# Performance work log

Hardware: AMD Instinct MI355X
Metric: run time of the kernel (lower is better)

## Reference

```python
"""Hybrid bidirectional encoder trunk: DEPTH layers with parallel head groups (Hymba-style).

Each layer: RMSNorm -> one combined input projection whose columns are partitioned among
three token mixers (head groups), all reading the same normalised input:
  A: windowed grouped-query attention (+-128 tokens) with a learned per-head sink logit and a
     T5 relative-position bias shared by all layers, computed in banded 128-query blocks;
  B: 2-D neighbourhood attention over the token grid (min(8,ROWS) x 16 clamped window), keys /
     values gathered per query row-block, learned per-head 2-D relative-position bias;
  C: grouped-query attention with per-head RMS-normalised q/k and 2-D axial rotary positions,
     swept in 128-query blocks over all positions.
Group outputs are RMS-normalised per group, concatenated and sent through one output
projection, added to the residual; then RMSNorm -> squared-ReLU MLP -> residual add.
Final RMSNorm.

Inputs:  x (BATCH, SEQ, D_MODEL) float32 plus per-layer parameters (stacked on a DEPTH axis).
Output:  (BATCH, SEQ, D_MODEL).
"""
import math
import jax, jax.numpy as jnp
from jax import lax
import numpy as np

D_MODEL = 2048
BATCH = 2
SEQ = 8192
DEPTH = 4

HEAD_DIM = 64
N_MIX_HEADS = D_MODEL // HEAD_DIM
A_HEADS = N_MIX_HEADS // 4
A_KV_HEADS = A_HEADS // 4
B_HEADS = N_MIX_HEADS // 4
C_HEADS = N_MIX_HEADS - A_HEADS - B_HEADS
C_KV_HEADS = C_HEADS // 4
A_W = A_HEADS * HEAD_DIM
A_KV_W = A_KV_HEADS * HEAD_DIM
B_W = B_HEADS * HEAD_DIM
C_W = C_HEADS * HEAD_DIM
C_KV_W = C_KV_HEADS * HEAD_DIM
MIX_WIDTH = A_W + B_W + C_W
IN_SIZES = [A_W, A_KV_W, A_KV_W, B_W, B_W, B_W, C_W, C_KV_W, C_KV_W]
IN_WIDTH = sum(IN_SIZES)
IN_SPLITS = [int(v) for v in np.cumsum(IN_SIZES)[:-1]]

WINDOW = 128
A_BLOCK = 128
T5_BUCKETS = 32
T5_MAX_DIST = 128
GRID_W = 64
NA_ROWS_MAX = 8
NA_COLS = 16
NA_QCOLS = 16
C_BLOCK = 128
ROPE_THETA = 10000.0
D_FF = 4 * D_MODEL
EPS = 1e-6
MASK_VALUE = -1e30


def rmsnorm(x, g):
    xf = x.astype(jnp.float32)
    y = xf * lax.rsqrt(jnp.mean(xf * xf, axis=-1, keepdims=True) + EPS)
    return (y * g.astype(jnp.float32)).astype(x.dtype)


def t5_bucket(rel):
    """Bidirectional T5 bucket of rel = key_pos - query_pos (int32 array)."""
    nb = T5_BUCKETS // 2
    max_exact = nb // 2
    base = jnp.where(rel > 0, nb, 0)
    n = jnp.abs(rel)
    nf = jnp.maximum(n, 1).astype(jnp.float32)
    large = max_exact + (jnp.log(nf / max_exact) / math.log(T5_MAX_DIST / max_exact)
                         * (nb - max_exact)).astype(jnp.int32)
    large = jnp.minimum(large, nb - 1)
    return base + jnp.where(n < max_exact, n, large)


def window_attention(q, k, v, sink, t5_table):
    """q (B,S,A_HEADS,Dh); k,v (B,S,A_KV_HEADS,Dh); sink (A_HEADS,); t5_table (T5_BUCKETS,A_HEADS)."""
    bsz, s_len = q.shape[0], q.shape[1]
    nb = s_len // A_BLOCK
    grp = A_HEADS // A_KV_HEADS
    qb = q.reshape(bsz, nb, A_BLOCK, A_KV_HEADS, grp, HEAD_DIM)

    def kv_blocks(t):
        tp = jnp.pad(t, ((0, 0), (A_BLOCK, A_BLOCK), (0, 0), (0, 0)))
        parts = [tp[:, o:o + s_len].reshape(bsz, nb, A_BLOCK, A_KV_HEADS, HEAD_DIM)
                 for o in (0, A_BLOCK, 2 * A_BLOCK)]
        return jnp.concatenate(parts, axis=2)

    kb, vb = kv_blocks(k), kv_blocks(v)
    qi = jnp.arange(A_BLOCK)[:, None]
    kj = jnp.arange(3 * A_BLOCK)[None, :]
    rel = kj - A_BLOCK - qi
    bias = t5_table[t5_bucket(rel)]
    bias = bias.transpose(2, 0, 1).reshape(A_KV_HEADS, grp, A_BLOCK, 3 * A_BLOCK).astype(jnp.float32)
    key_pos = jnp.arange(nb)[:, None] * A_BLOCK - A_BLOCK + jnp.arange(3 * A_BLOCK)[None, :]
    valid = ((jnp.abs(rel) <= WINDOW)[None]
             & ((key_pos >= 0) & (key_pos < s_len))[:, None, :])
    scale = HEAD_DIM ** -0.5
    s = jnp.einsum('bnqgrd,bnkgd->bngrqk', qb, kb).astype(jnp.float32) * scale + bias
    s = jnp.where(valid[None, :, None, None], s, MASK_VALUE)
    sink_l = jnp.broadcast_to(sink.astype(jnp.float32).reshape(1, 1, A_KV_HEADS, grp, 1, 1),
                              s.shape[:-1] + (1,))
    p = jax.nn.softmax(jnp.concatenate([s, sink_l], axis=-1), axis=-1)[..., :-1]
    o = jnp.einsum('bngrqk,bnkgd->bnqgrd', p.astype(v.dtype), vb)
    return o.reshape(bsz, s_len, A_W)


def neighborhood_attention(q, k, v, rpb):
    """q,k,v (B,S,B_HEADS,Dh); rpb (B_HEADS, 2*NA_ROWS_MAX-1, 2*NA_COLS-1)."""
    bsz, s_len = q.shape[0], q.shape[1]
    rows = s_len // GRID_W
    kr = min(NA_ROWS_MAX, rows)
    ncb = GRID_W // NA_QCOLS
    kbw = min(GRID_W, NA_COLS + NA_QCOLS)
    q5 = q.reshape(bsz, rows, GRID_W, B_HEADS, HEAD_DIM)
    k5 = k.reshape(bsz, rows, GRID_W, B_HEADS, HEAD_DIM)
    v5 = v.reshape(bsz, rows, GRID_W, B_HEADS, HEAD_DIM)
    r = jnp.arange(rows)
    row_start = jnp.clip(r - kr // 2, 0, rows - kr)
    row_idx = row_start[:, None] + jnp.arange(kr)[None, :]
    dr_idx = row_idx - r[:, None] + (NA_ROWS_MAX - 1)
    c = jnp.arange(GRID_W).reshape(ncb, NA_QCOLS)
    col_start = jnp.clip(c - NA_COLS // 2, 0, GRID_W - NA_COLS)
    kblk_start = jnp.clip(jnp.arange(ncb) * NA_QCOLS - NA_COLS // 2, 0, GRID_W - kbw)
    kcols = kblk_start[:, None] + jnp.arange(kbw)[None, :]
    kc = kcols[:, None, :]
    cs = col_start[:, :, None]
    col_valid = (kc >= cs) & (kc < cs + NA_COLS)
    dc_idx = jnp.clip(kc - c[:, :, None] + NA_COLS - 1, 0, 2 * NA_COLS - 2)
    scale = HEAD_DIM ** -0.5

    def row_block(args):
        q_r, ridx, dridx = args
        kg = k5[:, ridx][:, :, kcols]
        vg = v5[:, ridx][:, :, kcols]
        qg = q_r.reshape(bsz, ncb, NA_QCOLS, B_HEADS, HEAD_DIM)
        s = jnp.einsum('bmqhd,bimjhd->bmhqij', qg, kg).astype(jnp.float32) * scale
        bias = rpb[:, dridx][:, :, dc_idx]
        s = s + bias.transpose(2, 0, 3, 1, 4).astype(jnp.float32)[None]
        s = jnp.where(col_valid[None, :, None, :, None, :], s, MASK_VALUE)
        p = jax.nn.softmax(s.reshape(bsz, ncb, B_HEADS, NA_QCOLS, kr * kbw), axis=-1)
        p = p.reshape(s.shape).astype(v.dtype)
        o = jnp.einsum('bmhqij,bimjhd->bmqhd', p, vg)
        return o.reshape(bsz, GRID_W, B_HEADS, HEAD_DIM)

    o = lax.map(row_block, (q5.transpose(1, 0, 2, 3, 4), row_idx, dr_idx))
    return o.transpose(1, 0, 2, 3, 4).reshape(bsz, s_len, B_W)


def rope_axis(x, ang):
    """x (B,S,H,dp); ang (S, dp/2): rotate-half rotary on one grid axis."""
    x1, x2 = jnp.split(x, 2, axis=-1)
    cos = jnp.cos(ang)[None, :, None, :]
    sin = jnp.sin(ang)[None, :, None, :]
    return jnp.concatenate([x1 * cos - x2 * sin, x2 * cos + x1 * sin], axis=-1).astype(x.dtype)


def axial_rope(x, ang_row, ang_col):
    x_row, x_col = jnp.split(x, 2, axis=-1)
    return jnp.concatenate([rope_axis(x_row, ang_row), rope_axis(x_col, ang_col)], axis=-1)


def axial_global_attention(q, k, v, q_gain, k_gain):
    """q (B,S,C_HEADS,Dh); k,v (B,S,C_KV_HEADS,Dh); bidirectional, 128-query blocks."""
    bsz, s_len = q.shape[0], q.shape[1]
    grp = C_HEADS // C_KV_HEADS
    t = jnp.arange(s_len)
    row = (t // GRID_W).astype(jnp.float32)
    col = (t % GRID_W).astype(jnp.float32)
    axis_dim = HEAD_DIM // 2
    freqs = ROPE_THETA ** (-jnp.arange(0, axis_dim, 2, dtype=jnp.float32) / axis_dim)
    ang_row = row[:, None] * freqs[None, :]
    ang_col = col[:, None] * freqs[None, :]
    q = axial_rope(rmsnorm(q, q_gain), ang_row, ang_col)
    k = axial_rope(rmsnorm(k, k_gain), ang_row, ang_col)
    nb = s_len // C_BLOCK
    qb = q.reshape(bsz, nb, C_BLOCK, C_KV_HEADS, grp, HEAD_DIM).transpose(1, 0, 2, 3, 4, 5)
    scale = HEAD_DIM ** -0.5

    def block(q_blk):
        s = jnp.einsum('bqgrd,bkgd->bgrqk', q_blk, k).astype(jnp.float32) * scale
        p = jax.nn.softmax(s, axis=-1).astype(v.dtype)
        return jnp.einsum('bgrqk,bkgd->bqgrd', p, v)

    o = lax.map(block, qb)
    return o.transpose(1, 0, 2, 3, 4, 5).reshape(bsz, s_len, C_W)


def setup_inputs(seed: int = 0) -> dict:
    key = jax.random.key(seed)
    ks = jax.random.split(key, 16)
    f32 = jnp.float32

    def nrm(k, shape, scale):
        return jax.random.normal(k, shape, f32) * scale

    return {
        "x": nrm(ks[0], (BATCH, SEQ, D_MODEL), 1.0),
        "norm_mix": 1.0 + nrm(ks[1], (DEPTH, D_MODEL), 0.02),
        "w_in": nrm(ks[2], (DEPTH, D_MODEL, IN_WIDTH), D_MODEL ** -0.5),
        "a_sink": nrm(ks[3], (DEPTH, A_HEADS), 0.5),
        "t5_table": nrm(ks[4], (T5_BUCKETS, A_HEADS), 0.5),
        "b_rpb": nrm(ks[5], (DEPTH, B_HEADS, 2 * NA_ROWS_MAX - 1, 2 * NA_COLS - 1), 0.5),
        "c_q_gain": 1.0 + nrm(ks[6], (DEPTH, HEAD_DIM), 0.02),
        "c_k_gain": 1.0 + nrm(ks[7], (DEPTH, HEAD_DIM), 0.02),
        "out_gain_a": 1.0 + nrm(ks[8], (DEPTH, A_W), 0.02),
        "out_gain_b": 1.0 + nrm(ks[9], (DEPTH, B_W), 0.02),
        "out_gain_c": 1.0 + nrm(ks[10], (DEPTH, C_W), 0.02),
        "w_o": nrm(ks[11], (DEPTH, MIX_WIDTH, D_MODEL), MIX_WIDTH ** -0.5),
        "norm_mlp": 1.0 + nrm(ks[12], (DEPTH, D_MODEL), 0.02),
        "w_up": nrm(ks[13], (DEPTH, D_MODEL, D_FF), D_MODEL ** -0.5),
        "w_down": nrm(ks[14], (DEPTH, D_FF, D_MODEL), D_FF ** -0.5),
        "norm_final": 1.0 + nrm(ks[15], (D_MODEL,), 0.02),
    }


def reference(x, norm_mix, w_in, a_sink, t5_table, b_rpb, c_q_gain, c_k_gain,
              out_gain_a, out_gain_b, out_gain_c, w_o, norm_mlp, w_up, w_down, norm_final):
    bsz, s_len = x.shape[0], x.shape[1]
    for l in range(DEPTH):
        h = rmsnorm(x, norm_mix[l])
        proj = jnp.einsum('bsd,de->bse', h, w_in[l])
        qa, ka, va, qb, kb, vb, qc, kc, vc = jnp.split(proj, IN_SPLITS, axis=-1)
        oa = window_attention(qa.reshape(bsz, s_len, A_HEADS, HEAD_DIM),
                              ka.reshape(bsz, s_len, A_KV_HEADS, HEAD_DIM),
                              va.reshape(bsz, s_len, A_KV_HEADS, HEAD_DIM),
                              a_sink[l], t5_table)
        ob = neighborhood_attention(qb.reshape(bsz, s_len, B_HEADS, HEAD_DIM),
                                    kb.reshape(bsz, s_len, B_HEADS, HEAD_DIM),
                                    vb.reshape(bsz, s_len, B_HEADS, HEAD_DIM),
                                    b_rpb[l])
        oc = axial_global_attention(qc.reshape(bsz, s_len, C_HEADS, HEAD_DIM),
                                    kc.reshape(bsz, s_len, C_KV_HEADS, HEAD_DIM),
                                    vc.reshape(bsz, s_len, C_KV_HEADS, HEAD_DIM),
                                    c_q_gain[l], c_k_gain[l])
        mix = jnp.concatenate([rmsnorm(oa, out_gain_a[l]),
                               rmsnorm(ob, out_gain_b[l]),
                               rmsnorm(oc, out_gain_c[l])], axis=-1)
        x = x + jnp.einsum('bse,ed->bsd', mix, w_o[l])
        h = rmsnorm(x, norm_mlp[l])
        u = jax.nn.relu(jnp.einsum('bsd,df->bsf', h, w_up[l]))
        x = x + jnp.einsum('bsf,fd->bsd', u * u, w_down[l])
    return rmsnorm(x, norm_final)
```

## Files before the change

kernel.hip:

```cpp
#include <hip/hip_runtime.h>
#include <hip/hip_cooperative_groups.h>
#include <cstdio>
#include <cstdint>
namespace cg = cooperative_groups;
namespace pg8 {
#define PG8_LAS __attribute__((address_space(3)))
typedef unsigned short bf16_t;
typedef short bf16x8 __attribute__((ext_vector_type(8)));
typedef float f32x4 __attribute__((ext_vector_type(4)));
typedef unsigned u32x4 __attribute__((ext_vector_type(4)));
constexpr int BM = 256, BK = 64, HALF = 128, HTB = HALF * BK * 2  , STAGE_BYTES = 8 * HTB, NXCD = 8, WGM = 8;

__host__ __device__ __forceinline__ int lds_byte(int r, int c) { const int st = (r >> 4) * 2 + (c >> 5), rr = r & 15, cc = c & 31, ob = rr * 64 + cc * 2; return st * 1024 + (ob ^ (((ob >> 9) & 1) << 5)); }
__host__ __device__ __forceinline__ void stage_rc(int b, int& R, int& C) { const int st = b / 1024, sb = b % 1024, swz = sb ^ (((sb >> 9) & 1) << 5); R = (st >> 1) * 16 + swz / 64; C = (st & 1) * 32 + (swz % 64) / 2; }
__host__ __device__ __forceinline__ int perm32(int rho) { const int n = rho >> 4, i = rho & 15; return 8 * (i >> 2) + 4 * n + (i & 3); }

struct Unit { int pm, pn; };
struct Gemm { const bf16_t* A; const bf16_t* Bt; int M, N, K; };

struct StaticOrder {
    int nM, nN, nwg, G, c;
    __host__ __device__ void init(int M, int N, int G_, int c_) { nM = M / BM; nN = N / BM; nwg = nM * nN; G = G_; c = c_; }
    __host__ __device__ bool next(int i, Unit& u) const {
        const long L = (long)i * G + c; if (L >= nwg) return false;
        int wgid = (int)L; { const int q = nwg / NXCD, r = nwg % NXCD, xcd = wgid % NXCD, off = wgid / NXCD; wgid = (xcd < r ? xcd * (q + 1) : r * (q + 1) + (xcd - r) * q) + off; }
        const int nig = WGM * nN, gid = wgid / nig, fm = gid * WGM, gsz = (nM - fm) < WGM ? (nM - fm) : WGM;
        u.pm = fm + ((wgid % nig) % gsz); u.pn = (wgid % nig) / gsz; return true;
    }
    __device__ __forceinline__ void a_ready(const Unit&) const {}
    __device__ __forceinline__ void done(const Unit&) const {}
};

typedef float f32x2_t __attribute__((ext_vector_type(2))); typedef __bf16 bf16x2_t __attribute__((ext_vector_type(2)));
__device__ __forceinline__ unsigned cvt_pk_bf16(float lo, float hi) { f32x2_t v = {lo, hi}; bf16x2_t b = __builtin_convertvector(v, bf16x2_t); return __builtin_bit_cast(unsigned, b); }

template <int ACT  > struct EpiBf16 {
    static constexpr bool PERM = true, AFTER_DRAIN = false;
    bf16_t* O; int ldc; const PG8_LAS float* rstab;
    __device__ __forceinline__ void operator()(const f32x4 (&acc)[2][2][4][2], const Unit& u, int wr, int wc, int fr, int fq, int ui) const {
        const int row0 = u.pm * BM + wr * 64 + fr; const int col0 = u.pn * BM + 64 * wc + 8 * fq;
#pragma unroll
        for (int ai = 0; ai < 2; ++ai)
#pragma unroll
            for (int m = 0; m < 4; ++m) { const int row = row0 + ai * HALF + m * 16; bf16_t* rowp = O + (size_t)row * ldc + col0;
                const float rs = rstab[ui * 256 + wr * 64 + fr + ai * HALF + m * 16];
#pragma unroll
                for (int bj = 0; bj < 2; ++bj) { f32x4 v0 = acc[ai][bj][m][0] * rs, v1 = acc[ai][bj][m][1] * rs;
                    if (ACT == 2) {
#pragma unroll
                        for (int e = 0; e < 4; ++e) { const float a = fmaxf(v0[e], 0.f), b = fmaxf(v1[e], 0.f); v0[e] = a * a; v1[e] = b * b; } }
                    u32x4 w; w.x = cvt_pk_bf16(v0[0], v0[1]); w.y = cvt_pk_bf16(v0[2], v0[3]); w.z = cvt_pk_bf16(v1[0], v1[1]); w.w = cvt_pk_bf16(v1[2], v1[3]);
                    *(u32x4*)(rowp + 32 * bj) = w; } }
    }
};
struct EpiInProj {
    static constexpr bool PERM = true, AFTER_DRAIN = false;
    bf16_t* O; bf16_t* VT; const PG8_LAS float* rstab; const float* qgain; const float* kgain;
    __device__ __forceinline__ void operator()(const f32x4 (&acc)[2][2][4][2], const Unit& u, int wr, int wc, int fr, int fq, int ui) const {
        constexpr int LDC = 3840, SEQL = 8192;
        const int pn = u.pn, row0 = u.pm * BM + wr * 64 + fr, colh = pn * BM + 64 * wc;
        int mode = 0, vslot = 0;
        if (pn >= 9 && pn <= 12) mode = 1; else if (pn == 13) mode = 2; else if (pn == 14) { mode = 3; vslot = 10 + wc; }
        else if (pn == 7 || pn == 8) { mode = 3; vslot = 2 + 4 * (pn - 7) + wc; } else if (pn == 2 && wc >= 2) { mode = 3; vslot = wc - 2; }
        if (mode == 0) {
#pragma unroll
            for (int ai = 0; ai < 2; ++ai)
#pragma unroll
                for (int m = 0; m < 4; ++m) { const int row = row0 + ai * HALF + m * 16; bf16_t* rowp = O + (size_t)row * LDC + colh + 8 * fq;
                    const float rs = rstab[ui * 256 + wr * 64 + fr + ai * HALF + m * 16];
#pragma unroll
                    for (int bj = 0; bj < 2; ++bj) { const f32x4 v0 = acc[ai][bj][m][0] * rs, v1 = acc[ai][bj][m][1] * rs;
                        u32x4 w; w.x = cvt_pk_bf16(v0[0], v0[1]); w.y = cvt_pk_bf16(v0[2], v0[3]); w.z = cvt_pk_bf16(v1[0], v1[1]); w.w = cvt_pk_bf16(v1[2], v1[3]);
                        *(u32x4*)(rowp + 32 * bj) = w; }
                    __builtin_amdgcn_sched_barrier(0); }
        } else if (mode == 3) {
// ... 32 lines not shown
                        for (int e = 0; e < 8; ++e) { x[bj][e] = acc[ai][bj][m][e >> 2][e & 3] * rs; q += x[bj][e] * x[bj][e]; }
                    q += __shfl_xor(q, 16); q += __shfl_xor(q, 32);
                    const float rr = __builtin_amdgcn_rsqf(q * (1.f / 64.f) + 1e-6f) * osc;
                    int pos = row & (SEQL - 1); asm volatile("" : "+v"(pos));
#pragma unroll
                    for (int bj = 0; bj < 2; ++bj) { const float axv = (float)(bj ? (pos & 63) : (pos >> 6)) * fsc; float o[8];
#pragma unroll
                        for (int e = 0; e < 8; ++e) { const float y = x[bj][e] * rr * g[bj][e]; const float p = __shfl_xor(y, 32);
                            const float fr_ = (e == 0 ? 1.f : e == 1 ? 0.5623413251903491f : e == 2 ? 0.31622776601683794f : e == 3 ? 0.1778279410038923f : e == 4 ? 0.1f : e == 5 ? 0.05623413251903491f : e == 6 ? 0.031622776601683794f : 0.01778279410038923f);
                            const float ang = axv * fr_ * 0.15915494309189535f;
                            const float cs = __builtin_amdgcn_cosf(ang), sn = __builtin_amdgcn_sinf(ang);
                            o[e] = y * cs + sgn * p * sn; }
                        u32x4 w; w.x = cvt_pk_bf16(o[0], o[1]); w.y = cvt_pk_bf16(o[2], o[3]); w.z = cvt_pk_bf16(o[4], o[5]); w.w = cvt_pk_bf16(o[6], o[7]);
                        *(u32x4*)(rowp + 32 * bj) = w; }
                    __builtin_amdgcn_sched_barrier(0); }
        }
    }
};
typedef unsigned u32x2 __attribute__((ext_vector_type(2)));
struct EpiResBf16 {
    static constexpr bool PERM = true, AFTER_DRAIN = false;
    bf16_t* xb; int ldc; unsigned long long* ssq;
    __device__ __forceinline__ void operator()(const f32x4 (&acc)[2][2][4][2], const Unit& u, int wr, int wc, int fr, int fq, int ui) const {
        const int row0 = u.pm * BM + wr * 64 + fr; const int col0 = u.pn * BM + 64 * wc + 8 * fq;
#pragma unroll
        for (int ai = 0; ai < 2; ++ai) {
            u32x4 bs[4][2];
#pragma unroll
            for (int m = 0; m < 4; ++m) { const bf16_t* rowp = xb + (size_t)(row0 + ai * HALF + m * 16) * ldc + col0;
#pragma unroll
                for (int bj = 0; bj < 2; ++bj) bs[m][bj] = *(const u32x4*)(rowp + 32 * bj); }
#pragma unroll
            for (int m = 0; m < 4; ++m) { const int row = row0 + ai * HALF + m * 16; bf16_t* rowp = xb + (size_t)row * ldc + col0;
                float q = 0.f;
#pragma unroll
                for (int bj = 0; bj < 2; ++bj) { u32x4 w;
#pragma unroll
                    for (int p = 0; p < 4; ++p) { const f32x4 a = acc[ai][bj][m][p >> 1]; const unsigned b = bs[m][bj][p];
                        const float lo = __uint_as_float(b << 16) + a[2 * (p & 1)], hi = __uint_as_float(b & 0xffff0000u) + a[2 * (p & 1) + 1];
                        const unsigned pk = cvt_pk_bf16(lo, hi); w[p] = pk;
                        const float rl = __uint_as_float(pk << 16), rh = __uint_as_float(pk & 0xffff0000u); q += rl * rl + rh * rh; }
                    *(u32x4*)(rowp + 32 * bj) = w; }
                q += __shfl_xor(q, 16); q += __shfl_xor(q, 32);
                if (fq == 0) atomicAdd(ssq + row, (unsigned long long)(q * 16777216.f)); }
            asm volatile("" ::: "memory");
        }
    }
};

struct NoHook { static constexpr bool ENABLED = false; __device__ __forceinline__ void operator()(f32x4 (&)[2][2][4][2], int, int, int, int, int) const {} };
struct MixHook { static constexpr bool ENABLED = true; const PG8_LAS float* tab;
    __device__ __forceinline__ void operator()(f32x4 (&acc)[2][2][4][2], int t, int nt, int ui, int wr, int fr) const {
        int sel; if (t == 8) sel = 0; else if (t == 16) sel = 1; else if (t == nt) sel = 2; else return;
        const PG8_LAS float* f = tab + (ui * 3 + sel) * 256 + wr * 64 + fr;
#pragma unroll
        for (int ai = 0; ai < 2; ++ai)
#pragma unroll
            for (int m = 0; m < 4; ++m) { const float sc = f[ai * HALF + m * 16];
#pragma unroll
                for (int bj = 0; bj < 2; ++bj)
#pragma unroll
                    for (int n = 0; n < 2; ++n) acc[ai][bj][m][n] = acc[ai][bj][m][n] * sc; }
    }
};
template <class Epi, class Sched, bool ALIGN_EPI = false, bool SP2 = false, class Hook = NoHook, bool REVK = false>
// ... 157 lines not shown

struct Params {
    const float *x, *norm_mix, *w_in, *a_sink, *t5, *b_rpb, *c_q_gain, *c_k_gain, *og_a, *og_b, *og_c, *w_o, *norm_mlp, *w_up, *w_down, *norm_final;
    float* out; unsigned char* ws;
};
typedef const __attribute__((address_space(4))) Params* CP;
#define PP() ({ CP q_ = (CP)__builtin_amdgcn_kernarg_segment_ptr(); asm volatile("" : "+s"(q_)); q_; })

__device__ __forceinline__ float wave_sum(float v) {
#pragma unroll
    for (int o = 1; o < 64; o <<= 1) v += __shfl_xor(v, o);
    return v;
}
__device__ __forceinline__ unsigned pk_bf16(float lo, float hi) { return pg8::cvt_pk_bf16(lo, hi); }
__device__ __forceinline__ float bf_lo(unsigned w) { return __uint_as_float(w << 16); }
__device__ __forceinline__ float bf_hi(unsigned w) { return __uint_as_float(w & 0xffff0000u); }

constexpr int WI_IN = (DM / 64) * (INW / 32), WI_O = (DM / 64) * (DM / 32), WI_UP = (DM / 64) * (DFF / 32), WI_DN = (DFF / 64) * (DM / 32);
constexpr int W_PER_L = WI_IN + WI_O + WI_UP + WI_DN;
constexpr int W_DEFER = 6144;
struct WItem { const float* src; bf16_t* dst; const float* kg; int N, K; };
__device__ __forceinline__ void witem_desc(CP P, int l, int r, int lane, WItem& d) {
    unsigned char* ws = P->ws;
    const float* W; bf16_t* WT; const float* kgain; int K, N; const bool permute = true;
    if (r < WI_IN) { W = P->w_in + (size_t)l * DM * INW; K = DM; N = INW; WT = (bf16_t*)(ws + WS_WIN + l * SZ_WIN); kgain = P->norm_mix + l * DM; }
    else if ((r -= WI_IN) < WI_O) { W = P->w_o + (size_t)l * DM * DM; K = DM; N = DM; WT = (bf16_t*)(ws + WS_WO + l * SZ_WO);
        const int kk = 64 * (r / (DM / 32));
        kgain = kk < 512 ? P->og_a + l * 512 : kk < 1024 ? P->og_b + l * 512 - 512 : P->og_c + l * 1024 - 1024; }
    else if ((r -= WI_O) < WI_UP) { W = P->w_up + (size_t)l * DM * DFF; K = DM; N = DFF; WT = (bf16_t*)(ws + WS_WUP + l * SZ_WUP); kgain = P->norm_mlp + l * DM; }
    else { r -= WI_UP; W = P->w_down + (size_t)l * DFF * DM; K = DFF; N = DM; WT = (bf16_t*)(ws + WS_WDN + l * SZ_WDN); kgain = nullptr; }
    const int nblk = N / 32, kb = r / nblk, nb = r % nblk, k0 = 64 * kb, n0 = 32 * nb;
    const int d0 = permute ? (n0 & ~255) + 32 * (4 * (nb & 1) + ((nb & 7) >> 1)) : n0;
    const int g = lane & 7, nq = lane >> 3;
    d.src = W + (size_t)(k0 + 8 * g) * N + n0 + 4 * nq; d.dst = WT + (size_t)(d0 + 4 * nq) * K + k0 + 8 * g; d.kg = kgain ? kgain + k0 + 8 * g : nullptr; d.N = N; d.K = K;
}
__device__ __forceinline__ void witem_load(const WItem& d, f32x4 (&v)[8]) {
#pragma unroll
    for (int t = 0; t < 8; ++t) v[t] = __builtin_nontemporal_load((const f32x4*)(d.src + (size_t)t * d.N));
}
__device__ __forceinline__ void witem_finish(const WItem& d, f32x4 (&v)[8]) {
    if (d.kg) { const f32x4 g0 = *(const f32x4*)(d.kg), g1 = *(const f32x4*)(d.kg + 4);
#pragma unroll
        for (int t = 0; t < 4; ++t) { v[t] = v[t] * g0[t]; v[4 + t] = v[4 + t] * g1[t]; } }
#pragma unroll
    for (int j = 0; j < 4; ++j) { u32x4 o; o.x = pk_bf16(v[0][j], v[1][j]); o.y = pk_bf16(v[2][j], v[3][j]); o.z = pk_bf16(v[4][j], v[5][j]); o.w = pk_bf16(v[6][j], v[7][j]);
        __builtin_nontemporal_store(o, (u32x4*)(d.dst + (size_t)j * d.K)); }
}
template <class IDX>
__device__ __forceinline__ void weights_run(CP P, int total, int widx, int nw, int lane, const IDX& idx) {
    for (int it = widx; it < total; it += 2 * nw) {
        const bool two = it + nw < total;
        int la, ra, lb, rb; idx(it, la, ra); idx(two ? it + nw : it, lb, rb);
        WItem A, B; witem_desc(P, la, ra, lane, A); witem_desc(P, lb, rb, lane, B);
        f32x4 va[8], vb[8];
        witem_load(A, va); if (two) witem_load(B, vb);
        witem_finish(A, va); if (two) witem_finish(B, vb);
    }
}
__device__ __forceinline__ void weights_phase(CP P, LAS unsigned char* lds) {
    int tid_ = threadIdx.x; asm volatile("" : "+v"(tid_));
    const int lane = tid_ & 63, wave = __builtin_amdgcn_readfirstlane(tid_ >> 6);
    constexpr int REST = W_PER_L - W_DEFER;
    weights_run(P, DEPTH * REST, blockIdx.x * 8 + wave, gridDim.x * 8, lane,
                [](int i, int& l, int& r) { l = i / REST; const int j = i % REST; r = j < WI_IN ? j : j + W_DEFER; });
}
__device__ __forceinline__ void weights_deferred(CP P, int layer) {
    const int G = gridDim.x, c = blockIdx.x, rem = ((MTOK / 256) * (INW / 256)) % G;
    if (rem != 0 && c < rem) return;
    int tid_ = threadIdx.x; asm volatile("" : "+v"(tid_));
    const int lane = tid_ & 63, wave = __builtin_amdgcn_readfirstlane(tid_ >> 6);
    const int rank = rem ? c - rem : c, cnt = rem ? G - rem : G;
    weights_run(P, W_DEFER, rank * 8 + wave, cnt * 8, lane, [layer](int i, int& l, int& r) { l = layer; r = WI_IN + i; });
}

__device__ __forceinline__ void xinit_phase(const float* xin, bf16_t* xb, unsigned long long* ss) {
    int tid_ = threadIdx.x; asm volatile("" : "+v"(tid_));
    const int lane = tid_ & 63, wave = __builtin_amdgcn_readfirstlane(tid_ >> 6);
    const int gw = blockIdx.x * 8 + wave, NGW = gridDim.x * 8;
    for (int i = blockIdx.x * 512 + tid_; i < (2 * DEPTH + 3 * DEPTH) * MTOK; i += gridDim.x * 512) ss[MTOK + i] = 0ull;
    for (int row = gw; row < MTOK; row += NGW) {
        const f32x4* xr = (const f32x4*)(xin + (size_t)row * DM) + lane;
        u32x2* o = (u32x2*)(xb + (size_t)row * DM) + lane;
        float s = 0.f;
#pragma unroll
        for (int j = 0; j < 8; ++j) { const f32x4 v = xr[64 * j]; u32x2 w; w.x = pk_bf16(v.x, v.y); w.y = pk_bf16(v.z, v.w); o[64 * j] = w;
            const float a = bf_lo(w.x), b = bf_hi(w.x), c = bf_lo(w.y), d = bf_hi(w.y); s += (a * a + b * b) + (c * c + d * d); }
        s = wave_sum(s);
// ... 70 lines not shown
            bf16_t* dst = vt + ((size_t)(b * NVS + vs) * 64) * SEQ + pos;
#pragma unroll
            for (int j = 0; j < 8; ++j)
#pragma unroll
                for (int q = 0; q < 4; ++q) { const unsigned w = raw[j][q]; dst[(size_t)(8 * j + 2 * q) * SEQ] = (bf16_t)(w & 0xffffu); dst[(size_t)(8 * j + 2 * q + 1) * SEQ] = (bf16_t)(w >> 16); }
        }
    }
}

constexpr int KP = 144;
constexpr int ATT_TILE = 64 * KP;
constexpr int ATT_K = 0, ATT_V = 2 * ATT_TILE, ATT_BIAS = 4 * ATT_TILE;
__device__ __forceinline__ float sq2(unsigned w) { const float a = bf_lo(w), b = bf_hi(w); return a * a + b * b; }
__device__ __forceinline__ int t5_bucket(int rel) {
    const int base = rel > 0 ? 16 : 0; const int n = rel < 0 ? -rel : rel; int v;
    if (n < 8) v = n; else if (n < 12) v = 8; else if (n < 16) v = 9; else if (n < 23) v = 10; else if (n < 32) v = 11;
    else if (n < 46) v = 12; else if (n < 64) v = 13; else if (n < 91) v = 14; else v = 15;
    return base + v;
}
__device__ __forceinline__ int clampi(int v, int lo, int hi) { return v < lo ? lo : (v > hi ? hi : v); }

template <int MODE>
__device__ __forceinline__ void attn_unit(LAS unsigned char* lds, const bf16_t* proj, const bf16_t* vt, bf16_t* obuf,
                                          int b, int hk, int blk, const float* btab, const float* sink, unsigned long long* sg, bool build_lut) {
    int tid_ = threadIdx.x; asm volatile("" : "+v"(tid_));
    const int tid = tid_, lane = tid & 63, r = lane & 31, h = lane >> 5;
    const int w = __builtin_amdgcn_readfirstlane(tid >> 6);
    int qhead, qpos, qcol, kcol, vslot, ocol, T0, T1, w0 = 0, w1 = 0, grow = 0;
    if (MODE == 0)      { qhead = 4 * hk + (w >> 1); qpos = blk * 64 + 32 * (w & 1) + r; qcol = QA_OFF + 64 * qhead; kcol = KA_OFF + 64 * hk; vslot = hk; ocol = 64 * qhead;
                          T0 = blk - 2 < 0 ? 0 : blk - 2; T1 = blk + 2 > 127 ? 127 : blk + 2; }
    else if (MODE == 2) { qhead = 4 * hk + (w >> 1); qpos = blk * 64 + 32 * (w & 1) + r; qcol = QC_OFF + 64 * qhead; kcol = KC_OFF + 64 * hk; vslot = 10 + hk; ocol = 1024 + 64 * qhead;
                          T0 = 0; T1 = 127; }
    else                { qhead = hk; qpos = blk * 256 + 32 * w + r; qcol = QB_OFF + 64 * hk; kcol = KB_OFF + 64 * hk; vslot = 2 + hk; ocol = 512 + 64 * hk;
                          grow = 4 * blk + (w >> 1); T0 = clampi(4 * blk - 4, 0, 120); T1 = clampi(4 * blk - 1, 0, 120) + 7; w0 = clampi(grow - 4, 0, 120); w1 = w0 + 7; }
    LAS float* bias = (LAS float*)(lds + ATT_BIAS);
    float pen0[16], pen1[16];
    if (MODE == 0 && build_lut) {
        for (int idx = tid; idx < 4 * 384; idx += 512) { const int hh = idx / 384, rel = idx % 384 - 192;
            bias[idx] = (rel >= -128 && rel <= 128) ? btab[t5_bucket(rel) * 8 + 4 * hk + hh] * LOG2E : NEGBIG; }
    } else if (MODE == 1) {
        for (int idx = tid; idx < 15 * 128; idx += 512) { const int dr = idx >> 7, y = idx & 127; bias[idx] = btab[(hk * 15 + dr) * 31 + clampi(y - 48, 0, 30)] * LOG2E; }
        const int c = 32 * (w & 1) + r, cs = clampi(c - 8, 0, 48);
#pragma unroll
        for (int i = 0; i < 16; ++i) { const int k0 = 16 * (i >> 3) + 8 * h + (i & 7), k1 = k0 + 32;
            pen0[i] = (k0 >= cs && k0 < cs + 16) ? 0.f : NEGBIG; pen1[i] = (k1 >= cs && k1 < cs + 16) ? 0.f : NEGBIG; }
    }
    const size_t tokbase = (size_t)b * SEQ;
    const int srow = tid >> 3, sch = tid & 7;
    const bf16_t* kg = proj + (tokbase + srow) * INW + kcol + sch * 8;
    const bf16_t* vg = vt + ((size_t)(b * NVS + vslot) * 64 + srow) * SEQ + sch * 8;
// ... 50 lines not shown
            float ps = 0.f;
#pragma unroll
            for (int i = 0; i < 16; ++i) { s0[i] = __builtin_amdgcn_exp2f(s0[i] - mnew); s1[i] = __builtin_amdgcn_exp2f(s1[i] - mnew); ps += s0[i] + s1[i]; }
            l = l * alpha + ps;
#pragma unroll
            for (int i = 0; i < 16; ++i) { o0[i] *= alpha; o1[i] *= alpha; }
            u32x4 pw[4];
#pragma unroll
            for (int q = 0; q < 4; ++q) { pw[0][q] = pk_bf16(s0[2 * q], s0[2 * q + 1]); pw[1][q] = pk_bf16(s0[8 + 2 * q], s0[8 + 2 * q + 1]);
                                          pw[2][q] = pk_bf16(s1[2 * q], s1[2 * q + 1]); pw[3][q] = pk_bf16(s1[8 + 2 * q], s1[8 + 2 * q + 1]); }
            const LAS unsigned char* vb = lds + ATT_V + buf * ATT_TILE + r * KP + 16 * h;
#pragma unroll
            for (int ks = 0; ks < 4; ++ks) {
                const bf16x8 a0 = *(const LAS bf16x8*)(vb + 32 * ks);
                const bf16x8 a1 = *(const LAS bf16x8*)(vb + 32 * KP + 32 * ks);
                const bf16x8 pf = __builtin_bit_cast(bf16x8, pw[ks]);
                o0 = __builtin_amdgcn_mfma_f32_32x32x16_bf16(a0, pf, o0, 0, 0, 0);
                o1 = __builtin_amdgcn_mfma_f32_32x32x16_bf16(a1, pf, o1, 0, 0, 0);
            }
        }
        if (it + 1 < nT) { *(LAS u32x4*)(lds + ATT_K + (buf ^ 1) * ATT_TILE + sdst) = kreg; *(LAS u32x4*)(lds + ATT_V + (buf ^ 1) * ATT_TILE + sdst) = vreg; }
        __syncthreads();
    }
    l += __shfl_xor(l, 32);
    const float inv = 1.f / l;
    bf16_t* og = obuf + (tokbase + qpos) * DM + ocol + 4 * h;
    float qs = 0.f;
#pragma unroll
    for (int g = 0; g < 4; ++g) {
        u32x2 a, c;
        a.x = pk_bf16(o0[4 * g] * inv, o0[4 * g + 1] * inv); a.y = pk_bf16(o0[4 * g + 2] * inv, o0[4 * g + 3] * inv);
        c.x = pk_bf16(o1[4 * g] * inv, o1[4 * g + 1] * inv); c.y = pk_bf16(o1[4 * g + 2] * inv, o1[4 * g + 3] * inv);
        *(u32x2*)(og + 8 * g) = a; *(u32x2*)(og + 32 + 8 * g) = c;
        qs += sq2(a.x) + sq2(a.y) + sq2(c.x) + sq2(c.y);
    }
    qs += __shfl_xor(qs, 32);
    if (h == 0) atomicAdd(sg + tokbase + qpos, (unsigned long long)(qs * 16777216.f));
}

__device__ __forceinline__ void attn_b_unit(LAS unsigned char* lds, const bf16_t* proj, const bf16_t* vt, bf16_t* obuf, int b, int hk, int blk, const float* btab, unsigned long long* sg, bool build_lut) {
    int tid_ = threadIdx.x; asm volatile("" : "+v"(tid_));
    const int tid = tid_, lane = tid & 63, r = lane & 31, h = lane >> 5;
    const int w = __builtin_amdgcn_readfirstlane(tid >> 6);
    const int R0 = 4 * blk, ra = R0 + 2 * (w >> 2), m = w & 3;
    const int rq = ra + (r >> 4), c = 16 * m + (r & 15), qpos = rq * 64 + c;
    const int kc0 = clampi(16 * m - 8, 0, 32);
    const int qcol = QB_OFF + 64 * hk, kcol = KB_OFF + 64 * hk, vslot = 2 + hk, ocol = 512 + 64 * hk;
    const int T0 = clampi(R0 - 4, 0, 120), T1 = clampi(R0 - 1, 0, 120) + 7;
    const int wlo = clampi(ra - 4, 0, 120), whi = clampi(ra - 3, 0, 120) + 7;
    const int rsq = clampi(rq - 4, 0, 120);
    LAS float* bias = (LAS float*)(lds + ATT_BIAS);
    if (build_lut) for (int idx = tid; idx < 16 * 128; idx += 512) { const int dr = idx >> 7, y = idx & 127; bias[idx] = dr < 15 ? btab[(hk * 15 + dr) * 31 + clampi(y - 48, 0, 30)] * LOG2E : NEGBIG; }
    float pen[16];
    { const int cs = clampi(c - 8, 0, 48);
#pragma unroll
      for (int i = 0; i < 16; ++i) { const int kc = kc0 + 16 * (i >> 3) + 8 * h + (i & 7); pen[i] = (kc >= cs && kc < cs + 16) ? 0.f : NEGBIG; } }
    const size_t tokbase = (size_t)b * SEQ;
    const int srow = tid >> 3, sch = tid & 7;
    const bf16_t* kg = proj + (tokbase + srow) * INW + kcol + sch * 8;
    const bf16_t* vg = vt + ((size_t)(b * NVS + vslot) * 64 + srow) * SEQ + sch * 8;
    const unsigned sdst = srow * KP + sch * 16;
    u32x4 kreg, vreg;
    const bf16_t* qg = proj + (tokbase + qpos) * INW + qcol + 8 * h;
    bf16x8 qf[4];
#pragma unroll
    for (int ks = 0; ks < 4; ++ks) qf[ks] = *(const bf16x8*)(qg + 16 * ks);
// ... 28 lines not shown
            const float alpha = __builtin_amdgcn_exp2f(mrun - mnew);
            mrun = mnew;
            float ps = 0.f;
#pragma unroll
            for (int i = 0; i < 16; ++i) { s0[i] = __builtin_amdgcn_exp2f(s0[i] - mnew); ps += s0[i]; }
            l = l * alpha + ps;
#pragma unroll
            for (int i = 0; i < 16; ++i) { o0[i] *= alpha; o1[i] *= alpha; }
            u32x4 pw[2];
#pragma unroll
            for (int q = 0; q < 4; ++q) { pw[0][q] = pk_bf16(s0[2 * q], s0[2 * q + 1]); pw[1][q] = pk_bf16(s0[8 + 2 * q], s0[8 + 2 * q + 1]); }
            const LAS unsigned char* vb = lds + ATT_V + buf * ATT_TILE + r * KP + 2 * kc0 + 16 * h;
#pragma unroll
            for (int ks = 0; ks < 2; ++ks) {
                const bf16x8 a0 = *(const LAS bf16x8*)(vb + 32 * ks), a1 = *(const LAS bf16x8*)(vb + 32 * KP + 32 * ks);
                const bf16x8 pf = __builtin_bit_cast(bf16x8, pw[ks]);
                o0 = __builtin_amdgcn_mfma_f32_32x32x16_bf16(a0, pf, o0, 0, 0, 0);
                o1 = __builtin_amdgcn_mfma_f32_32x32x16_bf16(a1, pf, o1, 0, 0, 0);
            }
        }
        if (it + 1 < nT) { *(LAS u32x4*)(lds + ATT_K + (buf ^ 1) * ATT_TILE + sdst) = kreg; *(LAS u32x4*)(lds + ATT_V + (buf ^ 1) * ATT_TILE + sdst) = vreg; }
        __syncthreads();
    }
    l += __shfl_xor(l, 32);
    const float inv = 1.f / l;
    bf16_t* og = obuf + (tokbase + qpos) * DM + ocol + 4 * h;
    float qs = 0.f;
#pragma unroll
    for (int g = 0; g < 4; ++g) {
        u32x2 a, cc;
        a.x = pk_bf16(o0[4 * g] * inv, o0[4 * g + 1] * inv); a.y = pk_bf16(o0[4 * g + 2] * inv, o0[4 * g + 3] * inv);
        cc.x = pk_bf16(o1[4 * g] * inv, o1[4 * g + 1] * inv); cc.y = pk_bf16(o1[4 * g + 2] * inv, o1[4 * g + 3] * inv);
        *(u32x2*)(og + 8 * g) = a; *(u32x2*)(og + 32 + 8 * g) = cc;
        qs += sq2(a.x) + sq2(a.y) + sq2(cc.x) + sq2(cc.y);
    }
    qs += __shfl_xor(qs, 32);
    if (h == 0) atomicAdd(sg + tokbase + qpos, (unsigned long long)(qs * 16777216.f));
}

__device__ __forceinline__ void attn_c_unit(LAS unsigned char* lds, const bf16_t* proj, const bf16_t* vt, bf16_t* obuf, int b, int hk, int blk, float mref, unsigned long long* sg) {
    int tid_ = threadIdx.x; asm volatile("" : "+v"(tid_));
    const int tid = tid_, lane = tid & 63, r = lane & 31, h = lane >> 5;
    const int w = __builtin_amdgcn_readfirstlane(tid >> 6);
    const int qhead = 4 * hk + (w >> 1), qpos = blk * 128 + 64 * (w & 1) + r, qcol = QC_OFF + 64 * qhead, kcol = KC_OFF + 64 * hk, vslot = 10 + hk, ocol = 1024 + 64 * qhead;
    const size_t tokbase = (size_t)b * SEQ;
    const int srow = tid >> 3, sch = tid & 7;
// ... 84 lines not shown
        c.x = pk_bf16(o01[4 * g] * inv0, o01[4 * g + 1] * inv0); c.y = pk_bf16(o01[4 * g + 2] * inv0, o01[4 * g + 3] * inv0);
        *(u32x2*)(og + 8 * g) = a; *(u32x2*)(og + 32 + 8 * g) = c;
        qs0 += sq2(a.x) + sq2(a.y) + sq2(c.x) + sq2(c.y);
        a.x = pk_bf16(o10[4 * g] * inv1, o10[4 * g + 1] * inv1); a.y = pk_bf16(o10[4 * g + 2] * inv1, o10[4 * g + 3] * inv1);
        c.x = pk_bf16(o11[4 * g] * inv1, o11[4 * g + 1] * inv1); c.y = pk_bf16(o11[4 * g + 2] * inv1, o11[4 * g + 3] * inv1);
        *(u32x2*)(og + (size_t)32 * DM + 8 * g) = a; *(u32x2*)(og + (size_t)32 * DM + 32 + 8 * g) = c;
        qs1 += sq2(a.x) + sq2(a.y) + sq2(c.x) + sq2(c.y);
    }
    qs0 += __shfl_xor(qs0, 32); qs1 += __shfl_xor(qs1, 32);
    if (h == 0) { atomicAdd(sg + tokbase + qpos, (unsigned long long)(qs0 * 16777216.f)); atomicAdd(sg + tokbase + qpos + 32, (unsigned long long)(qs1 * 16777216.f)); }
}

__device__ __forceinline__ void attn_phase(CP P, LAS unsigned char* lds, int layer) {
    const bf16_t* proj = (const bf16_t*)(P->ws + WS_PROJ); const bf16_t* vt = (const bf16_t*)(P->ws + WS_VT); bf16_t* obuf = (bf16_t*)(P->ws + WS_O);
    const int G = gridDim.x;
    unsigned long long* sgA = (unsigned long long*)(P->ws + WS_SG) + (size_t)(3 * layer) * MTOK; unsigned long long* sgB = sgA + MTOK; unsigned long long* sgC = sgB + MTOK;
    {
        float gq = 0.f, gk = 0.f;
        for (int d = 0; d < 64; ++d) { gq = fmaxf(gq, fabsf(P->c_q_gain[layer * 64 + d])); gk = fmaxf(gk, fabsf(P->c_k_gain[layer * 64 + d])); }
        const float bound = 64.f * C2 * gq * gk;
        if (bound < 60.f) {
            for (int u = blockIdx.x; u < 8 * 64; u += G) attn_c_unit(lds, proj, vt, obuf, (u & 7) >> 2, u & 3, u >> 3, 0.f, sgC);
        } else {
            for (int u = blockIdx.x; u < 8 * 128; u += G) attn_unit<2>(lds, proj, vt, obuf, (u & 7) >> 2, u & 3, u >> 3, nullptr, nullptr, sgC, false);
        }
    }
    { int prev = -1; for (int u = blockIdx.x; u < 4 * 128; u += G) { attn_unit<0>(lds, proj, vt, obuf, (u & 3) >> 1, u & 1, u >> 2, P->t5, P->a_sink + layer * 8, sgA, (u & 1) != prev); prev = u & 1; } }
    { int prev = -1; for (int u = blockIdx.x; u < 16 * 32; u += G) { attn_b_unit(lds, proj, vt, obuf, (u & 15) >> 3, u & 7, u >> 4, P->b_rpb + (size_t)layer * 8 * 15 * 31, sgB, (u & 7) != prev); prev = u & 7; } }
}

__device__ __forceinline__ void mixnorm_phase(CP P, int layer) {
    int tid_ = threadIdx.x; asm volatile("" : "+v"(tid_));
    const int lane = tid_ & 63, wave = __builtin_amdgcn_readfirstlane(tid_ >> 6);
    const int gw = blockIdx.x * 8 + wave, NGW = gridDim.x * 8;
    const bf16_t* obuf = (const bf16_t*)(P->ws + WS_O); bf16_t* mix = (bf16_t*)(P->ws + WS_MIX);
    f32x4 g[4][2];
#pragma unroll
    for (int j = 0; j < 4; ++j) {
        const float* gp = (j == 0) ? P->og_a + layer * 512 + lane * 8 : (j == 1) ? P->og_b + layer * 512 + lane * 8 : P->og_c + layer * 1024 + (j - 2) * 512 + lane * 8;
        g[j][0] = *(const f32x4*)gp; g[j][1] = *(const f32x4*)(gp + 4);
    }
    for (int tok = gw; tok < MTOK; tok += NGW) {
        const u32x4* src = (const u32x4*)(obuf + (size_t)tok * DM) + lane;
        float v[4][8]; float ss[4];
#pragma unroll
        for (int j = 0; j < 4; ++j) { const u32x4 raw = src[64 * j]; ss[j] = 0.f;
#pragma unroll
            for (int q = 0; q < 4; ++q) { v[j][2 * q] = bf_lo(raw[q]); v[j][2 * q + 1] = bf_hi(raw[q]); ss[j] += v[j][2 * q] * v[j][2 * q] + v[j][2 * q + 1] * v[j][2 * q + 1]; } }
        const float sa = wave_sum(ss[0]), sb = wave_sum(ss[1]), sc = wave_sum(ss[2] + ss[3]);
        float rs[4]; rs[0] = rsqrtf(sa * (1.f / 512.f) + EPS); rs[1] = rsqrtf(sb * (1.f / 512.f) + EPS); rs[2] = rsqrtf(sc * (1.f / 1024.f) + EPS); rs[3] = rs[2];
        u32x4* dst = (u32x4*)(mix + (size_t)tok * DM) + lane;
// ... 171 lines not shown
```

Measured before the change: 7.811 ms.

## Overlap weight conversion with attention units and unpermute non-input weight layouts

The upfront weight-conversion phase now handles only layer 0's input projection. Each layer's remaining weight conversions and the next layer's input-projection weights are spread across the A and B attention units, with loads issued before the attention loop and finished after it. The goal is to hide weight fp32-to-bf16 conversion latency behind attention compute. It also drops the column permutation for non-input-projection weights and changes the epilogue column mapping to match. This adds register pressure in the attention kernels and a risk of layout mismatch.

Result: no change. 7.729 ms (median of 3 runs) (-1.0%).

```diff
diff --git a/kernel.hip b/kernel.hip
--- a/kernel.hip
+++ b/kernel.hip
@@ -38,7 +38,7 @@
     static constexpr bool PERM = true, AFTER_DRAIN = false;
     bf16_t* O; int ldc; const PG8_LAS float* rstab;
     __device__ __forceinline__ void operator()(const f32x4 (&acc)[2][2][4][2], const Unit& u, int wr, int wc, int fr, int fq, int ui) const {
-        const int row0 = u.pm * BM + wr * 64 + fr; const int col0 = u.pn * BM + 64 * wc + 8 * fq;
+        const int row0 = u.pm * BM + wr * 64 + fr; const int col0 = u.pn * BM + wc * 32 + 8 * fq;
 #pragma unroll
         for (int ai = 0; ai < 2; ++ai)
 #pragma unroll
@@ -50,7 +50,7 @@
 #pragma unroll
                         for (int e = 0; e < 4; ++e) { const float a = fmaxf(v0[e], 0.f), b = fmaxf(v1[e], 0.f); v0[e] = a * a; v1[e] = b * b; } }
                     u32x4 w; w.x = cvt_pk_bf16(v0[0], v0[1]); w.y = cvt_pk_bf16(v0[2], v0[3]); w.z = cvt_pk_bf16(v1[0], v1[1]); w.w = cvt_pk_bf16(v1[2], v1[3]);
-                    *(u32x4*)(rowp + 32 * bj) = w; } }
+                    *(u32x4*)(rowp + bj * HALF) = w; } }
     }
 };
 struct EpiInProj {
@@ -129,14 +129,14 @@
     static constexpr bool PERM = true, AFTER_DRAIN = false;
     bf16_t* xb; int ldc; unsigned long long* ssq;
     __device__ __forceinline__ void operator()(const f32x4 (&acc)[2][2][4][2], const Unit& u, int wr, int wc, int fr, int fq, int ui) const {
-        const int row0 = u.pm * BM + wr * 64 + fr; const int col0 = u.pn * BM + 64 * wc + 8 * fq;
+        const int row0 = u.pm * BM + wr * 64 + fr; const int col0 = u.pn * BM + wc * 32 + 8 * fq;
 #pragma unroll
         for (int ai = 0; ai < 2; ++ai) {
             u32x4 bs[4][2];
 #pragma unroll
             for (int m = 0; m < 4; ++m) { const bf16_t* rowp = xb + (size_t)(row0 + ai * HALF + m * 16) * ldc + col0;
 #pragma unroll
-                for (int bj = 0; bj < 2; ++bj) bs[m][bj] = *(const u32x4*)(rowp + 32 * bj); }
+                for (int bj = 0; bj < 2; ++bj) bs[m][bj] = *(const u32x4*)(rowp + bj * HALF); }
 #pragma unroll
             for (int m = 0; m < 4; ++m) { const int row = row0 + ai * HALF + m * 16; bf16_t* rowp = xb + (size_t)row * ldc + col0;
                 float q = 0.f;
@@ -147,7 +147,7 @@
                         const float lo = __uint_as_float(b << 16) + a[2 * (p & 1)], hi = __uint_as_float(b & 0xffff0000u) + a[2 * (p & 1) + 1];
                         const unsigned pk = cvt_pk_bf16(lo, hi); w[p] = pk;
                         const float rl = __uint_as_float(pk << 16), rh = __uint_as_float(pk & 0xffff0000u); q += rl * rl + rh * rh; }
-                    *(u32x4*)(rowp + 32 * bj) = w; }
+                    *(u32x4*)(rowp + bj * HALF) = w; }
                 q += __shfl_xor(q, 16); q += __shfl_xor(q, 32);
                 if (fq == 0) atomicAdd(ssq + row, (unsigned long long)(q * 16777216.f)); }
             asm volatile("" ::: "memory");
@@ -351,8 +351,8 @@
 struct WItem { const float* src; bf16_t* dst; const float* kg; int N, K; };
 __device__ __forceinline__ void witem_desc(CP P, int l, int r, int lane, WItem& d) {
     unsigned char* ws = P->ws;
-    const float* W; bf16_t* WT; const float* kgain; int K, N; const bool permute = true;
-    if (r < WI_IN) { W = P->w_in + (size_t)l * DM * INW; K = DM; N = INW; WT = (bf16_t*)(ws + WS_WIN + l * SZ_WIN); kgain = P->norm_mix + l * DM; }
+    const float* W; bf16_t* WT; const float* kgain; int K, N; bool permute = false;
+    if (r < WI_IN) { W = P->w_in + (size_t)l * DM * INW; K = DM; N = INW; WT = (bf16_t*)(ws + WS_WIN + l * SZ_WIN); kgain = P->norm_mix + l * DM; permute = true; }
     else if ((r -= WI_IN) < WI_O) { W = P->w_o + (size_t)l * DM * DM; K = DM; N = DM; WT = (bf16_t*)(ws + WS_WO + l * SZ_WO);
         const int kk = 64 * (r / (DM / 32));
         kgain = kk < 512 ? P->og_a + l * 512 : kk < 1024 ? P->og_b + l * 512 - 512 : P->og_c + l * 1024 - 1024; }
@@ -386,12 +386,17 @@
         witem_finish(A, va); if (two) witem_finish(B, vb);
     }
 }
+constexpr int W_ATT_OWN = W_PER_L - WI_IN - W_DEFER;
+static_assert(W_ATT_OWN + WI_IN <= 1024 * 16, "1024 A/B units x 8 waves x 2 items cover the attention-deferred list");
+__device__ __forceinline__ bool witem_att(int layer, int i, int& l, int& r) {
+    if (i < W_ATT_OWN) { l = layer; r = WI_IN + W_DEFER + i; return true; }
+    if (layer + 1 < DEPTH && i < W_ATT_OWN + WI_IN) { l = layer + 1; r = i - W_ATT_OWN; return true; }
+    return false;
+}
 __device__ __forceinline__ void weights_phase(CP P, LAS unsigned char* lds) {
     int tid_ = threadIdx.x; asm volatile("" : "+v"(tid_));
     const int lane = tid_ & 63, wave = __builtin_amdgcn_readfirstlane(tid_ >> 6);
-    constexpr int REST = W_PER_L - W_DEFER;
-    weights_run(P, DEPTH * REST, blockIdx.x * 8 + wave, gridDim.x * 8, lane,
-                [](int i, int& l, int& r) { l = i / REST; const int j = i % REST; r = j < WI_IN ? j : j + W_DEFER; });
+    weights_run(P, WI_IN, blockIdx.x * 8 + wave, gridDim.x * 8, lane, [](int i, int& l, int& r) { l = 0; r = i; });
 }
 __device__ __forceinline__ void weights_deferred(CP P, int layer) {
     const int G = gridDim.x, c = blockIdx.x, rem = ((MTOK / 256) * (INW / 256)) % G;
@@ -508,10 +513,14 @@
 
 template <int MODE>
 __device__ __forceinline__ void attn_unit(LAS unsigned char* lds, const bf16_t* proj, const bf16_t* vt, bf16_t* obuf,
-                                          int b, int hk, int blk, const float* btab, const float* sink, unsigned long long* sg, bool build_lut) {
+                                          int b, int hk, int blk, const float* btab, const float* sink, unsigned long long* sg, bool build_lut, CP WP, int wlayer, int wbase) {
     int tid_ = threadIdx.x; asm volatile("" : "+v"(tid_));
     const int tid = tid_, lane = tid & 63, r = lane & 31, h = lane >> 5;
     const int w = __builtin_amdgcn_readfirstlane(tid >> 6);
+    WItem wiA, wiB; f32x4 wva[8], wvb[8]; bool whA = false, whB = false;
+    if (MODE != 2 && wlayer >= 0) { int l_, r_;
+        whA = witem_att(wlayer, wbase + 2 * w, l_, r_); if (whA) { witem_desc(WP, l_, r_, lane, wiA); witem_load(wiA, wva); }
+        whB = witem_att(wlayer, wbase + 2 * w + 1, l_, r_); if (whB) { witem_desc(WP, l_, r_, lane, wiB); witem_load(wiB, wvb); } }
     int qhead, qpos, qcol, kcol, vslot, ocol, T0, T1, w0 = 0, w1 = 0, grow = 0;
     if (MODE == 0)      { qhead = 4 * hk + (w >> 1); qpos = blk * 64 + 32 * (w & 1) + r; qcol = QA_OFF + 64 * qhead; kcol = KA_OFF + 64 * hk; vslot = hk; ocol = 64 * qhead;
                           T0 = blk - 2 < 0 ? 0 : blk - 2; T1 = blk + 2 > 127 ? 127 : blk + 2; }
@@ -608,6 +617,7 @@
         if (it + 1 < nT) { *(LAS u32x4*)(lds + ATT_K + (buf ^ 1) * ATT_TILE + sdst) = kreg; *(LAS u32x4*)(lds + ATT_V + (buf ^ 1) * ATT_TILE + sdst) = vreg; }
         __syncthreads();
     }
+    if (MODE != 2) { if (whA) witem_finish(wiA, wva); if (whB) witem_finish(wiB, wvb); }
     l += __shfl_xor(l, 32);
     const float inv = 1.f / l;
     bf16_t* og = obuf + (tokbase + qpos) * DM + ocol + 4 * h;
@@ -624,10 +634,14 @@
     if (h == 0) atomicAdd(sg + tokbase + qpos, (unsigned long long)(qs * 16777216.f));
 }
 
-__device__ __forceinline__ void attn_b_unit(LAS unsigned char* lds, const bf16_t* proj, const bf16_t* vt, bf16_t* obuf, int b, int hk, int blk, const float* btab, unsigned long long* sg, bool build_lut) {
+__device__ __forceinline__ void attn_b_unit(LAS unsigned char* lds, const bf16_t* proj, const bf16_t* vt, bf16_t* obuf, int b, int hk, int blk, const float* btab, unsigned long long* sg, bool build_lut, CP WP, int wlayer, int wbase) {
     int tid_ = threadIdx.x; asm volatile("" : "+v"(tid_));
     const int tid = tid_, lane = tid & 63, r = lane & 31, h = lane >> 5;
     const int w = __builtin_amdgcn_readfirstlane(tid >> 6);
+    WItem wiA, wiB; f32x4 wva[8], wvb[8]; bool whA = false, whB = false;
+    if (wlayer >= 0) { int l_, r_;
+        whA = witem_att(wlayer, wbase + 2 * w, l_, r_); if (whA) { witem_desc(WP, l_, r_, lane, wiA); witem_load(wiA, wva); }
+        whB = witem_att(wlayer, wbase + 2 * w + 1, l_, r_); if (whB) { witem_desc(WP, l_, r_, lane, wiB); witem_load(wiB, wvb); } }
     const int R0 = 4 * blk, ra = R0 + 2 * (w >> 2), m = w & 3;
     const int rq = ra + (r >> 4), c = 16 * m + (r & 15), qpos = rq * 64 + c;
     const int kc0 = clampi(16 * m - 8, 0, 32);
@@ -702,6 +716,8 @@
         if (it + 1 < nT) { *(LAS u32x4*)(lds + ATT_K + (buf ^ 1) * ATT_TILE + sdst) = kreg; *(LAS u32x4*)(lds + ATT_V + (buf ^ 1) * ATT_TILE + sdst) = vreg; }
         __syncthreads();
     }
+    if (whA) witem_finish(wiA, wva);
+    if (whB) witem_finish(wiB, wvb);
     l += __shfl_xor(l, 32);
     const float inv = 1.f / l;
     bf16_t* og = obuf + (tokbase + qpos) * DM + ocol + 4 * h;
@@ -832,11 +848,11 @@
         if (bound < 60.f) {
             for (int u = blockIdx.x; u < 8 * 64; u += G) attn_c_unit(lds, proj, vt, obuf, (u & 7) >> 2, u & 3, u >> 3, 0.f, sgC);
         } else {
-            for (int u = blockIdx.x; u < 8 * 128; u += G) attn_unit<2>(lds, proj, vt, obuf, (u & 7) >> 2, u & 3, u >> 3, nullptr, nullptr, sgC, false);
-        }
-    }
-    { int prev = -1; for (int u = blockIdx.x; u < 4 * 128; u += G) { attn_unit<0>(lds, proj, vt, obuf, (u & 3) >> 1, u & 1, u >> 2, P->t5, P->a_sink + layer * 8, sgA, (u & 1) != prev); prev = u & 1; } }
-    { int prev = -1; for (int u = blockIdx.x; u < 16 * 32; u += G) { attn_b_unit(lds, proj, vt, obuf, (u & 15) >> 3, u & 7, u >> 4, P->b_rpb + (size_t)layer * 8 * 15 * 31, sgB, (u & 7) != prev); prev = u & 7; } }
+            for (int u = blockIdx.x; u < 8 * 128; u += G) attn_unit<2>(lds, proj, vt, obuf, (u & 7) >> 2, u & 3, u >> 3, nullptr, nullptr, sgC, false, P, -1, 0);
+        }
+    }
+    { int prev = -1; for (int u = blockIdx.x; u < 4 * 128; u += G) { attn_unit<0>(lds, proj, vt, obuf, (u & 3) >> 1, u & 1, u >> 2, P->t5, P->a_sink + layer * 8, sgA, (u & 1) != prev, P, layer, u * 16); prev = u & 1; } }
+    { int prev = -1; for (int u = blockIdx.x; u < 16 * 32; u += G) { attn_b_unit(lds, proj, vt, obuf, (u & 15) >> 3, u & 7, u >> 4, P->b_rpb + (size_t)layer * 8 * 15 * 31, sgB, (u & 7) != prev, P, layer, (512 + u) * 16); prev = u & 7; } }
 }
 
 __device__ __forceinline__ void mixnorm_phase(CP P, int layer) {
```
